# Kernel optimization log

Hardware: AMD Instinct MI355X
Metric: run time of the kernel (lower is better)

Reference implementation:

```python
import math
import jax
import jax.numpy as jnp
from jax import lax
import numpy as np

D_MODEL = 1024
BATCH = 16
SEQ = 256
DEPTH = 4
DEC_BATCH = 4
DEC_SEQ = 2048
PAST_LEN = 256

GRID_W = 64
ROPE_BASE = 10000.0
EPS = 1e-6
Q_BLOCK = 128
CHUNK = 128
D_FF = 4 * D_MODEL
N_MOD = 6

H_A = 4
NOPE_A = 64
ROPE_A = 32
V_A = 64
Q_RANK = 256
KV_RANK = 128
H_B = 4
DH_B = 32
H_C = 8
P_C = 64
N_C = 64
G_C = 2
CONV_K = 5
D_INNER = H_C * P_C
CONV_DIM = D_INNER + 2 * G_C * N_C

SPLIT_SIZES = (Q_RANK, KV_RANK, ROPE_A, H_B * 2 * DH_B, H_B * 2 * DH_B, H_B * 2 * DH_B, D_INNER, CONV_DIM, 2 * H_C)
D_IN_PROJ = sum(SPLIT_SIZES)
MIX_WIDTH = H_A * V_A + H_B * 2 * DH_B + D_INNER


def rmsnorm(x, g):
    xf = x.astype(jnp.float32)
    y = xf * lax.rsqrt(jnp.mean(xf * xf, axis=-1, keepdims=True) + EPS)
    return (y * g.astype(jnp.float32)).astype(x.dtype)


def grid_angles(n_tok, rot_dim):
    n_rows = n_tok // GRID_W
    rows = jnp.repeat(jnp.arange(n_rows, dtype=jnp.float32), GRID_W)
    cols = jnp.tile(jnp.arange(GRID_W, dtype=jnp.float32), n_rows)
    half = rot_dim // 2
    freqs = ROPE_BASE ** (-jnp.arange(0, half, 2, dtype=jnp.float32) / half)
    return rows[:, None] * freqs, cols[:, None] * freqs


def axial_rope(x, ang_r, ang_c):
    half = x.shape[-1] // 2
    extra = (1,) * (x.ndim - 3)

    def rot(xa, ang):
        m = xa.shape[-1] // 2
        cos = jnp.cos(ang).reshape(ang.shape[0], *extra, m)
        sin = jnp.sin(ang).reshape(ang.shape[0], *extra, m)
        x1 = xa[..., :m].astype(jnp.float32)
        x2 = xa[..., m:].astype(jnp.float32)
        return jnp.concatenate([x1 * cos - x2 * sin, x2 * cos + x1 * sin], axis=-1)

    out = jnp.concatenate([rot(x[..., :half], ang_r), rot(x[..., half:], ang_c)], axis=-1)
    return out.astype(x.dtype)


def to_query_blocks(q):
    b, n = q.shape[:2]
    return jnp.moveaxis(q.reshape(b, n // Q_BLOCK, Q_BLOCK, *q.shape[2:]), 1, 0)


def from_query_blocks(o):
    nb, b = o.shape[:2]
    return jnp.moveaxis(o, 0, 1).reshape(b, nb * Q_BLOCK, *o.shape[3:])


def softmax_attention(q, k, v):
    scale = q.shape[-1] ** -0.5
    kf = k.astype(jnp.float32)
    vf = v.astype(jnp.float32)

    def one_block(qb):
        s = jnp.einsum('bqhd,bkhd->bhqk', qb.astype(jnp.float32), kf) * scale
        p = jax.nn.softmax(s, axis=-1)
        return jnp.einsum('bhqk,bkhd->bqhd', p, vf)

    return from_query_blocks(lax.map(one_block, to_query_blocks(q))).astype(v.dtype)


def differential_attention(q, k, v, lam):
    scale = q.shape[-1] ** -0.5
    kf = k.astype(jnp.float32)
    vf = v.astype(jnp.float32)

    def one_block(qb):
        s = jnp.einsum('bqhmd,bkhmd->bmhqk', qb.astype(jnp.float32), kf) * scale
        p = jax.nn.softmax(s, axis=-1)
        w = p[:, 0] - lam * p[:, 1]
        return jnp.einsum('bhqk,bkhd->bqhd', w, vf)

    return from_query_blocks(lax.map(one_block, to_query_blocks(q))).astype(v.dtype)


def diff_lambda(p, layer):
    lam_init = 0.8 - 0.6 * math.exp(-0.3 * layer)
    lq1 = p['diff_lq1'].astype(jnp.float32)
    lk1 = p['diff_lk1'].astype(jnp.float32)
    lq2 = p['diff_lq2'].astype(jnp.float32)
    lk2 = p['diff_lk2'].astype(jnp.float32)
    lam = jnp.exp(jnp.sum(lq1 * lk1)) - jnp.exp(jnp.sum(lq2 * lk2)) + lam_init
    return lam, lam_init


def ssd_scan(x, dt, a_neg, b_in, c_in, h0):
    bsz, n = x.shape[:2]
    nc = n // CHUNK
    rep = H_C // G_C
    xc = x.astype(jnp.float32).reshape(bsz, nc, CHUNK, H_C, P_C)
    bc = jnp.repeat(b_in.astype(jnp.float32), rep, axis=2).reshape(bsz, nc, CHUNK, H_C, N_C)
    cc = jnp.repeat(c_in.astype(jnp.float32), rep, axis=2).reshape(bsz, nc, CHUNK, H_C, N_C)
    dtc = dt.reshape(bsz, nc, CHUNK, H_C)
    a_cum = jnp.cumsum(dtc * a_neg, axis=2)
    seg = a_cum[:, :, :, None, :] - a_cum[:, :, None, :, :]
    lower = jnp.tril(jnp.ones((CHUNK, CHUNK), dtype=bool))[:, :, None]
    decay_in = jnp.exp(jnp.where(lower, seg, -jnp.inf))
    scores = jnp.einsum('bcihn,bcjhn->bcijh', cc, bc) * decay_in
    y_diag = jnp.einsum('bcijh,bcjh,bcjhp->bcihp', scores, dtc, xc)
    decay_end = jnp.exp(a_cum[:, :, -1:, :] - a_cum)
    states = jnp.einsum('bcjhn,bcjh,bcjhp->bchpn', bc, decay_end * dtc, xc)
    chunk_decay = jnp.exp(a_cum[:, :, -1, :])

    def step(h, inp):
        dec, st = inp
        return dec[:, :, None, None] * h + st, h

    h_final, h_prev = lax.scan(step, h0.astype(jnp.float32),
                               (jnp.moveaxis(chunk_decay, 1, 0), jnp.moveaxis(states, 1, 0)))
    h_prev = jnp.moveaxis(h_prev, 0, 1)
    y_off = jnp.einsum('bcihn,bchpn->bcihp', cc, h_prev) * jnp.exp(a_cum)[..., None]
    return (y_diag + y_off).reshape(bsz, n, H_C, P_C), h_final


def dwconv(u, w, bias):
    out = lax.conv_general_dilated(u, w[:, None, :].astype(u.dtype), window_strides=(1,),
                                   padding=[(CONV_K // 2, CONV_K // 2)],
                                   dimension_numbers=('NWC', 'WIO', 'NWC'),
                                   feature_group_count=u.shape[-1])
    return out + bias


def ssm_mixer(z, xbc, dt_raw, p, h0):
    bsz, n = z.shape[:2]
    xbc = jax.nn.silu(dwconv(xbc, p['ssm_conv_w'], p['ssm_conv_b']))
    xs, b_in, c_in = jnp.split(xbc, [D_INNER, D_INNER + G_C * N_C], axis=-1)
    xs = xs.reshape(bsz, n, H_C, P_C)
    b_in = b_in.reshape(bsz, n, G_C, N_C)
    c_in = c_in.reshape(bsz, n, G_C, N_C)
    dt = jax.nn.softplus(dt_raw.astype(jnp.float32).reshape(bsz, n, 2, H_C)
                         + p['ssm_dt_bias'].astype(jnp.float32))
    a_neg = -jnp.exp(p['ssm_A_log'].astype(jnp.float32))
    y_f, h_f = ssd_scan(xs, dt[:, :, 0], a_neg[0], b_in, c_in, h0[:, 0])
    y_b, h_b = ssd_scan(xs[:, ::-1], dt[:, ::-1, 1], a_neg[1], b_in[:, ::-1], c_in[:, ::-1], h0[:, 1])
    y = y_f + y_b[:, ::-1] + p['ssm_D'].astype(jnp.float32)[:, None] * xs.astype(jnp.float32)
    y = y.reshape(bsz, n, D_INNER) * jax.nn.silu(z.astype(jnp.float32))
    y = rmsnorm(y, p['ssm_norm_g']).astype(z.dtype)
    return y, jnp.stack([h_f, h_b], axis=1)


def mla_expand(ckv, krope, p):
    bsz, n = ckv.shape[:2]
    kv = (ckv @ p['w_ukv']).reshape(bsz, n, H_A, NOPE_A + V_A)
    k_nope, v = kv[..., :NOPE_A], kv[..., NOPE_A:]
    k_rope = jnp.broadcast_to(krope[:, :, None, :], (bsz, n, H_A, ROPE_A))
    k = rmsnorm(jnp.concatenate([k_nope, k_rope], axis=-1), p['mla_qk_norm_k'])
    return k, v


def rope_tail(x, ang_r, ang_c):
    return jnp.concatenate([x[..., :NOPE_A], axial_rope(x[..., NOPE_A:], ang_r, ang_c)], axis=-1)


def mixing_sublayer(h, p, layer, ctx):
    bsz, n, _ = h.shape
    offs = np.cumsum(SPLIT_SIZES)[:-1].tolist()
    cq, ckv, krope, dq, dk, dv, z, xbc, dt_raw = jnp.split(h @ p['w_in'], offs, axis=-1)
    q_a = (rmsnorm(cq, p['mla_q_norm_g']) @ p['w_uq']).reshape(bsz, n, H_A, NOPE_A + ROPE_A)
    q_a = rmsnorm(q_a, p['mla_qk_norm_q'])
    ckv = rmsnorm(ckv, p['mla_kv_norm_g'])
    k_a, v_a = mla_expand(ckv, krope, p)
    q_d = rmsnorm(dq.reshape(bsz, n, H_B, 2, DH_B), p['diff_q_norm_g'])
    k_d = rmsnorm(dk.reshape(bsz, n, H_B, 2, DH_B), p['diff_k_norm_g'])
    v_d = dv.reshape(bsz, n, H_B, 2 * DH_B)
    if ctx is None:
        ctx_out = (ckv, krope, k_d.reshape(bsz, n, H_B, 2 * DH_B), v_d)
        h0 = jnp.zeros((bsz, 2, H_C, P_C, N_C), jnp.float32)
    else:
        ckv_c, krope_c, kd_c, vd_c, h0 = ctx
        ang_r, ang_c = grid_angles(n, ROPE_A)
        q_a = rope_tail(q_a, ang_r, ang_c)
        k_a = rope_tail(k_a, ang_r, ang_c)
        q_d = axial_rope(q_d, ang_r, ang_c)
        k_d = axial_rope(k_d, ang_r, ang_c)
        k_ac, v_ac = mla_expand(ckv_c, krope_c, p)
        k_a = jnp.concatenate([k_ac, k_a], axis=1)
        v_a = jnp.concatenate([v_ac, v_a], axis=1)
        k_d = jnp.concatenate([kd_c.reshape(bsz, -1, H_B, 2, DH_B), k_d], axis=1)
        v_d = jnp.concatenate([vd_c, v_d], axis=1)
        ctx_out = None
    o_a = softmax_attention(q_a, k_a, v_a).reshape(bsz, n, H_A * V_A)
    lam, lam_init = diff_lambda(p, layer)
    o_d = differential_attention(q_d, k_d, v_d, lam)
    o_d = (rmsnorm(o_d, p['diff_subln_g']) * (1.0 - lam_init)).reshape(bsz, n, H_B * 2 * DH_B)
    o_c, h_last = ssm_mixer(z, xbc, dt_raw, p, h0)
    out = jnp.concatenate([o_a, o_d, o_c], axis=-1) @ p['w_out']
    if ctx is None:
        return out, (ctx_out[0], ctx_out[1], ctx_out[2], ctx_out[3], h_last)
    return out, None


def trunk_layer(x, mod, p, layer, ctx):
    shift1, scale1, gate1, shift2, scale2, gate2 = jnp.split(mod, N_MOD, axis=-1)
    h = rmsnorm(x, p['norm1_g']) * (1.0 + scale1) + shift1
    mix, ctx_out = mixing_sublayer(h, p, layer, ctx)
    x = x + gate1 * mix
    h = rmsnorm(x, p['norm2_g']) * (1.0 + scale2) + shift2
    u = jnp.square(jax.nn.relu(h @ p['w_ff1']))
    x = x + gate2 * (u @ p['w_ff2'])
    return x, ctx_out


def setup_inputs(seed: int = 0) -> dict:
    key = jax.random.key(seed)
    ks = iter(jax.random.split(key, 40))

    def nrm(shape, scale):
        return jax.random.normal(next(ks), shape, jnp.float32) * scale

    def gain(shape):
        return 1.0 + 0.02 * jax.random.normal(next(ks), shape, jnp.float32)

    dt0 = jnp.exp(jax.random.uniform(next(ks), (DEPTH, 2, H_C), jnp.float32,
                                     minval=math.log(1e-3), maxval=math.log(1e-1)))
    return {
        'x_prompt': nrm((BATCH, SEQ, D_MODEL), 1.0),
        'x_sample': nrm((DEC_BATCH, DEC_SEQ, D_MODEL), 1.0),
        'cache_mla_ckv': nrm((DEC_BATCH, DEPTH, PAST_LEN, KV_RANK), 1.0),
# ... rest of the reference not shown
```

## Files before the change

### kernel.hip

```cpp
#include <hip/hip_runtime.h>
#include <hip/hip_cooperative_groups.h>
#include <stdint.h>
#include <stdio.h>
namespace cg = cooperative_groups;

#ifndef MULTI_LAUNCH
#define MULTI_LAUNCH 0
#endif

#define DI __device__ __forceinline__
#define LAS __attribute__((address_space(3)))
typedef unsigned short bf16_t;
typedef short bf16x8 __attribute__((ext_vector_type(8)));
typedef short s16x4 __attribute__((ext_vector_type(4)));
typedef float f32x16 __attribute__((ext_vector_type(16)));
typedef float f32x4 __attribute__((ext_vector_type(4)));
typedef unsigned u32x4 __attribute__((ext_vector_type(4)));
typedef unsigned u32x2 __attribute__((ext_vector_type(2)));
#define MFMA32(a, b, c) __builtin_amdgcn_mfma_f32_32x32x16_bf16((a), (b), (c), 0, 0, 0)

constexpr int D = 1024, TP = 4096, TS = 8192, T = 12288, DEPTH = 4, PAST = 256;
constexpr int NPROJ = 2480, NPROJP = 2560, DFF = 4096;
constexpr int NKEY = 4096 + 4 * 2304;
constexpr int C_CQ = 0, C_CKV = 256, C_KR = 384, C_DQ = 416, C_DK = 672, C_DV = 928, C_Z = 1184, C_XBC = 1696, C_DT = 2464;
// ... 117 lines not shown
    }
  }
  __syncthreads();
}

constexpr int HALF_LDS = 75776;
constexpr int LDS_BYTES = 2 * HALF_LDS;
constexpr int PITCH64 = 144;
constexpr int PITCH128 = 272;
constexpr int PITCH96 = 208;

DI void transpose_tile4(const float* src, int K, int N, bf16_t* dst, int t0, int ncols, char* lds) {
  float* tile = (float*)lds;
  const int tid = get_tid4();
  f32x4 v[4][4];
#pragma unroll
  for (int q = 0; q < 4; ++q) {
    const int k0 = ((t0 + q) / ncols) * 64, n0 = ((t0 + q) % ncols) * 64;
#pragma unroll
    for (int i = 0; i < 4; ++i) {
      const int r = (tid >> 4) + 16 * i, c4 = (tid & 15) * 4;
      v[q][i] = (f32x4){0.f, 0.f, 0.f, 0.f};
      if (n0 + c4 < N) v[q][i] = *(const f32x4*)(src + (size_t)(k0 + r) * N + n0 + c4);
    }
  }
  __syncthreads();
#pragma unroll
  for (int q = 0; q < 4; ++q)
#pragma unroll
    for (int i = 0; i < 4; ++i) {
      const int r = (tid >> 4) + 16 * i, c4 = (tid & 15) * 4;
      float* t = tile + q * (64 * 65) + r * 65 + c4;
      t[0] = v[q][i][0]; t[1] = v[q][i][1]; t[2] = v[q][i][2]; t[3] = v[q][i][3];
    }
  __syncthreads();
#pragma unroll
  for (int q = 0; q < 4; ++q) {
    const int k0 = ((t0 + q) / ncols) * 64, n0 = ((t0 + q) % ncols) * 64;
    const float* tq = tile + q * (64 * 65);
#pragma unroll
    for (int i = 0; i < 2; ++i) {
      const int n = (tid >> 3) + 32 * i, kc = (tid & 7) * 8;
      u32x4 w;
      w[0] = pk2(tq[(kc + 0) * 65 + n], tq[(kc + 1) * 65 + n]);
      w[1] = pk2(tq[(kc + 2) * 65 + n], tq[(kc + 3) * 65 + n]);
      w[2] = pk2(tq[(kc + 4) * 65 + n], tq[(kc + 5) * 65 + n]);
      w[3] = pk2(tq[(kc + 6) * 65 + n], tq[(kc + 7) * 65 + n]);
      *(u32x4*)(dst + (size_t)(n0 + n) * K + k0 + kc) = w;
    }
  }
}

DI void mod_item(const Params& p, int item, char* lds) {
  float* sc = (float*)lds;
  float* red = sc + 5 * 1024;
  const int tid = get_tid4(), lane = tid & 63, w = tid >> 6;
  const int l = item / 96, j0 = (item % 96) * 64;
  __syncthreads();
  for (int i = tid; i < 5 * 1024; i += 256) {
    const int r = i >> 10, k = i & 1023;
    const float v = (r == 0) ? p.in[8][k] : p.in[7][(r - 1) * 1024 + k];
    sc[i] = v / (1.f + __expf(-v));
  }
  __syncthreads();
  const float* W = p.in[11] + (size_t)l * 1024 * 6144 + j0 + lane;
  float a0 = 0.f, a1 = 0.f, a2 = 0.f, a3 = 0.f, a4 = 0.f;
  const int kb = w * 256;
#pragma unroll 32
  for (int k = 0; k < 256; ++k) {
    const float wv = W[(size_t)(kb + k) * 6144];
    a0 += sc[kb + k] * wv; a1 += sc[1024 + kb + k] * wv; a2 += sc[2048 + kb + k] * wv; a3 += sc[3072 + kb + k] * wv; a4 += sc[4096 + kb + k] * wv;
  }
  red[(w * 5 + 0) * 64 + lane] = a0; red[(w * 5 + 1) * 64 + lane] = a1; red[(w * 5 + 2) * 64 + lane] = a2;
  red[(w * 5 + 3) * 64 + lane] = a3; red[(w * 5 + 4) * 64 + lane] = a4;
  __syncthreads();
  for (int i = tid; i < 320; i += 256) {
    const int r = i / 64, c = i % 64;
    const float s = red[(0 * 5 + r) * 64 + c] + red[(1 * 5 + r) * 64 + c] + red[(2 * 5 + r) * 64 + c] + red[(3 * 5 + r) * 64 + c];
    float* mod = (float*)(p.ws + OFF_MOD);
    mod[((size_t)l * 5 + r) * 6144 + j0 + c] = s + p.in[12][(size_t)l * 6144 + j0 + c];
  }
}

constexpr int TR_N_IN = 16 * 40 / 4, TR_N_OUT = 16 * 16 / 4, TR_N_F1 = 16 * 64 / 4, TR_N_F2 = 64 * 16 / 4, TR_N_UQ = 4 * 6 / 4, TR_N_UKV = 2 * 8 / 4;
constexpr int TR_PER_L = TR_N_IN + TR_N_OUT + TR_N_F1 + TR_N_F2 + TR_N_UQ + TR_N_UKV;
DI void tr_item(const Params& p, int it, char* lds) {
  const int l = it / TR_PER_L; int r = it % TR_PER_L;
  if (r < TR_N_IN) { transpose_tile4(p.in[13] + (size_t)l * 1024 * NPROJ, 1024, NPROJ, (bf16_t*)(p.ws + OFF_WIN) + (size_t)l * NPROJP * 1024, r * 4, 40, lds); return; }
  r -= TR_N_IN;
  if (r < TR_N_OUT) { transpose_tile4(p.in[14] + (size_t)l * 1024 * 1024, 1024, 1024, (bf16_t*)(p.ws + OFF_WOUT) + (size_t)l * 1024 * 1024, r * 4, 16, lds); return; }
  r -= TR_N_OUT;
  if (r < TR_N_F1) { transpose_tile4(p.in[34] + (size_t)l * 1024 * 4096, 1024, 4096, (bf16_t*)(p.ws + OFF_WFF1) + (size_t)l * 4096 * 1024, r * 4, 64, lds); return; }
  r -= TR_N_F1;
  if (r < TR_N_F2) { transpose_tile4(p.in[35] + (size_t)l * 4096 * 1024, 4096, 1024, (bf16_t*)(p.ws + OFF_WFF2) + (size_t)l * 1024 * 4096, r * 4, 16, lds); return; }
  r -= TR_N_F2;
  if (r < TR_N_UQ) { transpose_tile4(p.in[17] + (size_t)l * 256 * 384, 256, 384, (bf16_t*)(p.ws + OFF_WUQ) + (size_t)l * 384 * 256, r * 4, 6, lds); return; }
  r -= TR_N_UQ;
  transpose_tile4(p.in[18] + (size_t)l * 128 * 512, 128, 512, (bf16_t*)(p.ws + OFF_WUKV) + (size_t)l * 512 * 128, r * 4, 8, lds);
}
DI void setup_phase(const Params& p, char* lds) {
  constexpr int N_TR = TR_PER_L, N_MOD = 384, N_ROPE = 64;
  static_assert((N_MOD + N_TR) % 2 == 0, "pairing");
  if (blockIdx.x == 0 && get_tid() < 4) {
    const int l = get_tid();
    float d1 = 0.f, d2 = 0.f;
    for (int k = 0; k < 32; ++k) { d1 += p.in[23][l * 32 + k] * p.in[24][l * 32 + k]; d2 += p.in[25][l * 32 + k] * p.in[26][l * 32 + k]; }
    const float lam_init = 0.8f - 0.6f * expf(-0.3f * (float)l);
    float* lamp = (float*)(p.ws + OFF_LAM);
    lamp[l * 2] = expf(d1) - expf(d2) + lam_init; lamp[l * 2 + 1] = lam_init;
  }
  const int hb = get_hb();
  lds += hb * HALF_LDS;
  for (int pair = blockIdx.x; pair < (N_MOD + N_TR) / 2; pair += gridDim.x) {
    const int item = pair * 2 + hb;
    if (item < N_MOD) { mod_item(p, item, lds); continue; }
    tr_item(p, item - N_MOD, lds);
  }
  for (int it = blockIdx.x; it < N_ROPE; it += gridDim.x) {
    {
      const int idx = it * 512 + get_tid();
      const int pos = idx >> 4, j = idx & 15;
      const float fr = __builtin_amdgcn_exp2f(-(float)(j & 7) * (13.287712379549449f / 8.f));
      const float base = (j < 8) ? (float)(pos >> 6) : (float)(pos & 63);
      float rev = base * fr * 0.15915494309189535f;
      rev -= floorf(rev);
      float* tab = (float*)(p.ws + OFF_ROPE);
      tab[idx * 2 + 0] = __builtin_amdgcn_cosf(rev);
      tab[idx * 2 + 1] = __builtin_amdgcn_sinf(rev);
    }
  }
}

DI const float* x_row_in(const Params& p, int l, int m) {
  if (l == 0) return m < TP ? p.in[0] + (size_t)m * D : p.in[1] + (size_t)(m - TP) * D;
  return p.out + (size_t)m * D;
}
DI void norm_phase(const Params& p, int l, int which) {
  const int tid = get_tid(), lane = tid & 63, w = tid >> 6;
  const float* g = p.in[which == 0 ? 9 : 10] + (size_t)l * D;
  const float* modl = (const float*)(p.ws + OFF_MOD) + (size_t)l * 5 * 6144;
  bf16_t* hbuf = (bf16_t*)(p.ws + OFF_HBUF);
  constexpr int RW = 6;
  for (int item = blockIdx.x; item < T / (8 * RW); item += gridDim.x) {
    const int m0 = item * 8 * RW + w * RW;
    f32x4 v[RW][4];
#pragma unroll
    for (int rr = 0; rr < RW; ++rr) {
      if (which == 0 && l == 0) {
        const float* x = x_row_in(p, 0, m0 + rr);
#pragma unroll
        for (int i = 0; i < 4; ++i) v[rr][i] = *(const f32x4*)(x + i * 256 + lane * 4);
      } else {
        const bf16_t* x = (const bf16_t*)(p.ws + OFF_XB) + (size_t)(m0 + rr) * D;
#pragma unroll
        for (int i = 0; i < 4; ++i) { const u32x2 r = *(const u32x2*)(x + i * 256 + lane * 4); v[rr][i] = (f32x4){bflo(r[0]), bfhi(r[0]), bflo(r[1]), bfhi(r[1])}; }
      }
    }
    f32x4 gg[4];
#pragma unroll
    for (int i = 0; i < 4; ++i) gg[i] = *(const f32x4*)(g + i * 256 + lane * 4);
#pragma unroll
    for (int rr = 0; rr < RW; ++rr) {
      const int m = m0 + rr;
      const float* mod = modl + (size_t)modrow_of(m) * 6144 + (which == 0 ? 0 : 3072);
      float ss = 0.f;
#pragma unroll
      for (int i = 0; i < 4; ++i) ss += v[rr][i][0] * v[rr][i][0] + v[rr][i][1] * v[rr][i][1] + v[rr][i][2] * v[rr][i][2] + v[rr][i][3] * v[rr][i][3];
      ss = wave_sum(ss);
      const float rstd = rsqrtf(ss * (1.f / D) + EPS);
#pragma unroll
      for (int i = 0; i < 4; ++i) {
        const int c = i * 256 + lane * 4;
        const f32x4 sh = *(const f32x4*)(mod + c), scl = *(const f32x4*)(mod + 1024 + c);
        float o[4];
#pragma unroll
        for (int e = 0; e < 4; ++e) o[e] = v[rr][i][e] * rstd * gg[i][e] * (1.f + scl[e]) + sh[e];
        u32x2 wv; wv[0] = pk2(o[0], o[1]); wv[1] = pk2(o[2], o[3]);
        *(u32x2*)(hbuf + (size_t)m * D + c) = wv;
      }
    }
  }
}

DI int lds_byte2(int r, int c) { const int st = (r >> 4) * 2 + (c >> 5), ob = (r & 15) * 64 + (c & 31) * 2; return st * 1024 + (ob ^ (((ob >> 9) & 1) << 5)); }
DI void stage_rc2(int b, int& R, int& C) { const int st = b >> 10, sb = b & 1023, swz = sb ^ (((sb >> 9) & 1) << 5); R = (st >> 1) * 16 + swz / 64; C = (st & 1) * 32 + (swz % 64) / 2; }
#define WAIT_V0() asm volatile("s_waitcnt vmcnt(0)" ::: "memory")
DI bool unit_next(int vb, int i, int nM, int nN, int& pm, int& pn) {
  const int nwg = nM * nN;
  const long L = (long)i * gridDim.x + vb; if (L >= nwg) return false;
  int wgid = (int)L; { const int q = nwg / 8, r = nwg % 8, xcd = wgid % 8, off = wgid / 8; wgid = (xcd < r ? xcd * (q + 1) : r * (q + 1) + (xcd - r) * q) + off; }
  const int nig = 8 * nN, gid = wgid / nig, fm = gid * 8, gsz = (nM - fm) < 8 ? (nM - fm) : 8;
  pm = fm + ((wgid % nig) % gsz); pn = (wgid % nig) / gsz; return true;
}
template <int BM, class Epi>
DI void gemm_phase(const bf16_t* __restrict__ A, int lda, const bf16_t* __restrict__ Bt, int ldb, int K, int nM, int nN, char* shm, int vb, Epi epi) {
  constexpr int BK = 64, TILE_B = 256 * BK * 2, GL = 4, STAGE_B = 2 * TILE_B, GLA = BM / 64, MB = BM / 32;
  const int tid = get_tid(), wid = tid >> 6, lane = tid & 63, wr = wid >> 2, wc = wid & 3, fr = lane & 15, fq = lane >> 4;
  int sR[GL], sC[GL];
#pragma unroll
  for (int i = 0; i < GL; ++i) stage_rc2(wid * 1024 + i * 8192 + lane * 16, sR[i], sC[i]);
#define SA_(b) (shm + (b) * STAGE_B)
#define SB_(b) (shm + (b) * STAGE_B + TILE_B)
#define GLDS_STAGE(buf, Ab_, Bb_, kt) do { _Pragma("unroll") for (int i = 0; i < GL; ++i) { \
    if (i < GLA) __builtin_amdgcn_global_load_lds((const unsigned*)((Ab_) + (size_t)sR[i] * lda + (kt) * BK + sC[i]), (LAS unsigned*)(SA_(buf) + wid * 1024 + i * 8192), 16, 0, 0); \
    __builtin_amdgcn_global_load_lds((const unsigned*)((Bb_) + (size_t)sR[i] * ldb + (kt) * BK + sC[i]), (LAS unsigned*)(SB_(buf) + wid * 1024 + i * 8192), 16, 0, 0); } } while (0)
  int pm, pn;
  if (!unit_next(vb, 0, nM, nN, pm, pn)) return;
  const int nt = K / BK;
  GLDS_STAGE(0, A + (size_t)pm * BM * lda, Bt + (size_t)pn * 256 * ldb, 0);
#pragma unroll 1
  for (int ui = 0;; ++ui) {
    int npm = 0, npn = 0;
    const bool hn = unit_next(vb, ui + 1, nM, nN, npm, npn);
    f32x4 acc[MB][4];
#pragma unroll
    for (int m = 0; m < MB; ++m)
#pragma unroll
      for (int n = 0; n < 4; ++n) acc[m][n] = (f32x4){0.f, 0.f, 0.f, 0.f};
    WAIT_V0(); __syncthreads();
#pragma unroll 1
    for (int t = 0; t < nt; ++t) {
      const int cur = t & 1;
      {
        const bool last = t + 1 >= nt;
        if (!last || hn) {
          const bf16_t* Ab = A + (size_t)(last ? npm : pm) * BM * lda + (last ? 0 : (t + 1) * BK);
          const bf16_t* Bb = Bt + (size_t)(last ? npn : pn) * 256 * ldb + (last ? 0 : (t + 1) * BK);
          GLDS_STAGE(cur ^ 1, Ab, Bb, 0);
        }
      }
      if constexpr (BM == 192) {
        bf16x8 At[2][MB], Bf[2][4];
#pragma unroll
        for (int ks = 0; ks < 2; ++ks) {
#pragma unroll
          for (int n = 0; n < 4; ++n) Bf[ks][n] = *(const bf16x8*)(SB_(cur) + lds_byte2(wc * 64 + n * 16 + fr, ks * 32 + fq * 8));
#pragma unroll
          for (int m = 0; m < MB; ++m) At[ks][m] = *(const bf16x8*)(SA_(cur) + lds_byte2(wr * (BM / 2) + m * 16 + fr, ks * 32 + fq * 8));
          __builtin_amdgcn_sched_barrier(0);
        }
#pragma unroll
        for (int ks = 0; ks < 2; ++ks) {
#pragma unroll
          for (int m = 0; m < MB; ++m)
#pragma unroll
            for (int n = 0; n < 4; ++n) acc[m][n] = __builtin_amdgcn_mfma_f32_16x16x32_bf16(Bf[ks][n], At[ks][m], acc[m][n], 0, 0, 0);
          __builtin_amdgcn_sched_barrier(0);
        }
      } else {
#pragma unroll
        for (int ks = 0; ks < 2; ++ks) {
          bf16x8 At[MB], Bf[4];
#pragma unroll
          for (int n = 0; n < 4; ++n) Bf[n] = *(const bf16x8*)(SB_(cur) + lds_byte2(wc * 64 + n * 16 + fr, ks * 32 + fq * 8));
#pragma unroll
          for (int m = 0; m < MB; ++m) At[m] = *(const bf16x8*)(SA_(cur) + lds_byte2(wr * (BM / 2) + m * 16 + fr, ks * 32 + fq * 8));
          __builtin_amdgcn_sched_barrier(0);
#pragma unroll
          for (int m = 0; m < MB; ++m)
#pragma unroll
            for (int n = 0; n < 4; ++n) acc[m][n] = __builtin_amdgcn_mfma_f32_16x16x32_bf16(Bf[n], At[m], acc[m][n], 0, 0, 0);
          __builtin_amdgcn_sched_barrier(0);
        }
      }
      if (t + 1 < nt) { WAIT_V0(); __syncthreads(); }
    }
    const int brow = pm * BM, bcol = pn * 256;
    if constexpr (Epi::PRELOAD) {
      u32x2 xr[MB][4];
#pragma unroll
      for (int m = 0; m < MB; ++m)
#pragma unroll
        for (int n = 0; n < 4; ++n) xr[m][n] = epi.preload(brow + wr * (BM / 2) + m * 16 + fr, bcol + wc * 64 + n * 16 + fq * 4);
#pragma unroll
      for (int m = 0; m < MB; ++m)
#pragma unroll
        for (int n = 0; n < 4; ++n) epi(brow + wr * (BM / 2) + m * 16 + fr, bcol + wc * 64 + n * 16 + fq * 4, acc[m][n], xr[m][n]);
    } else {
#pragma unroll
      for (int m = 0; m < MB; ++m)
#pragma unroll
        for (int n = 0; n < 4; ++n) epi(brow + wr * (BM / 2) + m * 16 + fr, bcol + wc * 64 + n * 16 + fq * 4, acc[m][n]);
    }
    if (!hn) break;
    pm = npm; pn = npn;
  }
  __syncthreads();
#undef SA_
#undef SB_
#undef GLDS_STAGE
}

struct EpiInProj {
  static constexpr bool PRELOAD = false;
  bf16_t* proj; float* dt;
  DI void operator()(int m, int n, const f32x4& v) const {
    u32x2 o; o[0] = pk2(v[0], v[1]); o[1] = pk2(v[2], v[3]);
    *(u32x2*)(proj + (size_t)m * NPROJP + n) = o;
    if (n >= C_DT && n < NPROJ) *(f32x4*)(dt + (size_t)m * 16 + (n - C_DT)) = v;
  }
};
struct EpiResid {
  static constexpr bool PRELOAD = true;
  const float* xin_p; const float* xin_s;
  bf16_t* xb; float* xout_f;
  const float* gate;
  DI u32x2 preload(int m, int n) const { return xin_p ? (u32x2){0u, 0u} : *(const u32x2*)(xb + (size_t)m * D + n); }
  DI void operator()(int m, int n, const f32x4& v, const u32x2& r) const {
    const f32x4 g = *(const f32x4*)(gate + (size_t)modrow_of(m) * 6144 + n);
    f32x4 x0;
    if (xin_p) { const float* xi = (m < TP) ? xin_p + (size_t)m * D : xin_s + (size_t)(m - TP) * D; x0 = *(const f32x4*)(xi + n); }
    else x0 = (f32x4){bflo(r[0]), bfhi(r[0]), bflo(r[1]), bfhi(r[1])};
    const f32x4 x1 = x0 + g * v;
    if (xout_f) *(f32x4*)(xout_f + (size_t)m * D + n) = x1;
    else { u32x2 o; o[0] = pk2(x1[0], x1[1]); o[1] = pk2(x1[2], x1[3]); *(u32x2*)(xb + (size_t)m * D + n) = o; }
  }
};
struct EpiFF1 {
  static constexpr bool PRELOAD = false;
  bf16_t* u;
  DI void operator()(int m, int n, const f32x4& v) const {
    float r[4];
#pragma unroll
    for (int e = 0; e < 4; ++e) { const float t = v[e] > 0.f ? v[e] : 0.f; r[e] = t * t; }
    u32x2 o; o[0] = pk2(r[0], r[1]); o[1] = pk2(r[2], r[3]);
    *(u32x2*)(u + (size_t)m * DFF + n) = o;
  }
};

DI void rope_block(f32x16& v, const float* tab, int pos, int half) {
  const float* t = tab + (size_t)pos * 32;
#pragma unroll
  for (int q = 0; q < 2; ++q)
#pragma unroll
    for (int r = 0; r < 4; ++r) {
      const int fi = q * 8 + r + 4 * half;
      const float c = t[fi * 2], s = t[fi * 2 + 1];
      const float x1 = v[q * 8 + r], x2 = v[q * 8 + r + 4];
      v[q * 8 + r] = x1 * c - x2 * s;
      v[q * 8 + r + 4] = x2 * c + x1 * s;
    }
}
DI void store_block_bf16(bf16_t* dst, const f32x16& v, int half) {
#pragma unroll
  for (int q = 0; q < 4; ++q) {
    u32x2 wv; wv[0] = pk2(v[4 * q], v[4 * q + 1]); wv[1] = pk2(v[4 * q + 2], v[4 * q + 3]);
    *(u32x2*)(dst + 8 * q + 4 * half) = wv;
  }
}
DI f32x16 gain_block(const float* g, int half) {
  f32x16 o;
#pragma unroll
  for (int q = 0; q < 4; ++q) { const f32x4 v = *(const f32x4*)(g + 8 * q + 4 * half); o[4 * q] = v[0]; o[4 * q + 1] = v[1]; o[4 * q + 2] = v[2]; o[4 * q + 3] = v[3]; }
  return o;
}
DI float sumsq16(const f32x16& v) { float s = 0.f;
#pragma unroll
  for (int i = 0; i < 16; ++i) s += v[i] * v[i];
  return s; }

DI void mla_q_item(const Params& p, int l, int item4, char* lds) {
  const int item = item4 >> 2, head0 = item4 & 3;
  const int lane = get_tid() & 63, w = get_tid() >> 6, l32 = lane & 31, half = lane >> 5;
  {
    const bf16_t* Wg = (const bf16_t*)(p.ws + OFF_WUQ) + ((size_t)l * 384 + head0 * 96) * 256;
    u32x4 t[6];
#pragma unroll
    for (int i = 0; i < 6; ++i) { const int c = get_tid() + 512 * i; t[i] = *(const u32x4*)(Wg + (size_t)(c >> 5) * 256 + (c & 31) * 8); }
    __syncthreads();
#pragma unroll
    for (int i = 0; i < 6; ++i) { const int c = get_tid() + 512 * i; *(u32x4*)(lds + (c >> 5) * 528 + (c & 31) * 16) = t[i]; }
    if (get_tid() < 64) *(f32x4*)(lds + 50688 + get_tid() * 16) = *(const f32x4*)(p.in[15] + (size_t)l * 256 + get_tid() * 4);
  }
  const int tok = item * 256 + w * 32 + l32;
  const bf16_t* proj = (const bf16_t*)(p.ws + OFF_PROJ) + (size_t)tok * NPROJP + C_CQ;
  const float* gq = p.in[15] + (size_t)l * 256;
  float ss = 0.f;
  u32x4 raw[16];
#pragma unroll
  for (int s = 0; s < 16; ++s) raw[s] = *(const u32x4*)(proj + 16 * s + 8 * half);
#pragma unroll
  for (int s = 0; s < 16; ++s) {
#pragma unroll
    for (int e = 0; e < 4; ++e) { const float a = bflo(raw[s][e]), b = bfhi(raw[s][e]); ss += a * a + b * b; }
  }
  ss += xor32(ss);
  const float rstd = rsqrtf(ss * (1.f / 256.f) + EPS);
  __syncthreads();
  bf16x8 fr[16];
#pragma unroll
  for (int s = 0; s < 16; ++s) {
    const f32x4 g0 = *(const f32x4*)(lds + 50688 + (16 * s + 8 * half) * 4), g1 = *(const f32x4*)(lds + 50688 + (16 * s + 8 * half + 4) * 4);
    u32x4 o;
    o[0] = pk2(bflo(raw[s][0]) * rstd * g0[0], bfhi(raw[s][0]) * rstd * g0[1]);
    o[1] = pk2(bflo(raw[s][1]) * rstd * g0[2], bfhi(raw[s][1]) * rstd * g0[3]);
    o[2] = pk2(bflo(raw[s][2]) * rstd * g1[0], bfhi(raw[s][2]) * rstd * g1[1]);
    o[3] = pk2(bflo(raw[s][3]) * rstd * g1[2], bfhi(raw[s][3]) * rstd * g1[3]);
    fr[s] = __builtin_bit_cast(bf16x8, o);
  }
  const bf16_t* W = (const bf16_t*)(p.ws + OFF_WUQ) + (size_t)l * 384 * 256;
  const float* gqk = p.in[19] + (size_t)l * 96;
  const float* tab = (const float*)(p.ws + OFF_ROPE);
  const bool rope = tok >= TP;
  const int pos = rope ? ((tok - TP) & 2047) : 0;
  const float qscale = 0.10206207261596577f * 1.4426950408889634f;
  bf16_t* qa = (bf16_t*)(p.ws + OFF_QA) + (size_t)tok * 384;
#pragma unroll 1
  for (int head = head0; head < head0 + 1; ++head) {
    f32x16 acc[3];
// ... 786 lines not shown
        for (int s = 0; s < 2; ++s) {
          u32x4 pf; pf[0] = pk2(S[kb][8 * s], S[kb][8 * s + 1]); pf[1] = pk2(S[kb][8 * s + 2], S[kb][8 * s + 3]); pf[2] = pk2(S[kb][8 * s + 4], S[kb][8 * s + 5]); pf[3] = pk2(S[kb][8 * s + 6], S[kb][8 * s + 7]);
          const bf16x8 pfr = __builtin_bit_cast(bf16x8, pf);
#pragma unroll
          for (int dvb = 0; dvb < 2; ++dvb) {
            const char* va = Vs + cur * VT + (dvb * 32 + l32) * PITCH64 + (kb * 32 + 16 * s + 4 * half) * 2;
            u32x4 av; const u32x2 lo = *(const u32x2*)va, hi = *(const u32x2*)(va + 16);
            av[0] = lo[0]; av[1] = lo[1]; av[2] = hi[0]; av[3] = hi[1];
            O[dvb] = MFMA32(__builtin_bit_cast(bf16x8, av), pfr, O[dvb]);
          }
        }
      if (t + 1 < nt) lstore(cur ^ 1);
      __syncthreads();
    }
    lsum += xor32(lsum);
    const float coef = (mp == 0) ? 1.f / lsum : -lam / lsum;
#pragma unroll
    for (int dvb = 0; dvb < 2; ++dvb)
#pragma unroll
      for (int r = 0; r < 16; ++r) R[dvb][r] += O[dvb][r] * coef;
  }
  {
    constexpr int XO = 32768;
    float* xo = (float*)(lds + XO);
    if (hbk == 1) {
#pragma unroll
      for (int dvb = 0; dvb < 2; ++dvb)
#pragma unroll
        for (int r = 0; r < 16; ++r) xo[((w * 2 + dvb) * 16 + r) * 64 + lane] = R[dvb][r];
    }
    __syncthreads();
    if (hbk == 1) return;
    const float* xi = (const float*)(lds_blk + HALF_LDS + XO);
#pragma unroll
    for (int dvb = 0; dvb < 2; ++dvb)
#pragma unroll
      for (int r = 0; r < 16; ++r) R[dvb][r] += xi[((w * 2 + dvb) * 16 + r) * 64 + lane];
  }
  float ss = sumsq16(R[0]) + sumsq16(R[1]);
  ss += xor32(ss);
  const float rstd = rsqrtf(ss * (1.f / 64.f) + EPS) * (1.f - lam_init);
  const float* gs = p.in[27] + (size_t)l * 64;
  bf16_t* mix = (bf16_t*)(p.ws + OFF_MIX) + (size_t)tok * 1024 + 256 + head * 64;
#pragma unroll
  for (int dvb = 0; dvb < 2; ++dvb) {
    { const f32x16 gb = gain_block(gs + dvb * 32, half);
#pragma unroll
      for (int r = 0; r < 16; ++r) R[dvb][r] *= rstd * gb[r]; }
    store_block_bf16(mix + dvb * 32, R[dvb], half);
  }
}

DI void run_phase(const Params& p, int ph, char* lds, int* s_item, int vb) {
#ifdef ONLY_SUB
  const int l = (ph - 1) / 10, sub = ONLY_SUB;
  if (ONLY_SUB == 10) { setup_phase(p, lds); return; }
#else
  if (ph == 0) { setup_phase(p, lds); return; }
  const int l = (ph - 1) / 10, sub = (ph - 1) % 10;
#endif
  const float* modl = (const float*)(p.ws + OFF_MOD) + (size_t)l * 5 * 6144;
  switch (sub) {
    case 0: norm_phase(p, l, 0); break;
    case 1: {
      EpiInProj epi{(bf16_t*)(p.ws + OFF_PROJ), (float*)(p.ws + OFF_DT)};
      const bf16_t* A = (const bf16_t*)(p.ws + OFF_HBUF);
      const bf16_t* Bt = (const bf16_t*)(p.ws + OFF_WIN) + (size_t)l * NPROJP * 1024;
      gemm_phase<256>(A, 1024, Bt, 1024, 1024, 48, 10, lds, vb, epi);
    } break;
    case 2: prep_phase(p, l, lds); break;
    case 3: {
      const int hb = get_hb();
      for (int pair = blockIdx.x; pair < NCHUNK * 4; pair += gridDim.x) ssd_states_item(p, l, pair * 2 + hb, lds + hb * HALF_LDS);
    } break;
    case 4: ssd_scan_phase(p, l); break;
    case 5: {
      unsigned* ctr = (unsigned*)(p.ws + OFF_CTR) + l;
      const int hb = get_hb();
      for (;;) {
        __syncthreads();
        if (threadIdx.x == 0) *s_item = (int)atomicAdd(ctr, 1u);
        __syncthreads();
        const int it = *s_item;
        const int n_tail = (l + 1 < DEPTH) ? TR_PER_L / 2 : 0;
        if (it >= 672 + n_tail) break;
        if (it >= 672) { tr_item(p, (l + 1) * TR_PER_L + (it - 672) * 2 + hb, lds + hb * HALF_LDS); continue; }
        if (it < 96) ssd_y_item(p, l, it, lds);
        else if (it < 224) attn_mla_item(p, (it - 96) * 2 + hb, lds + hb * HALF_LDS);
        else if (it < 480) attn_diff_item(p, l, it - 224, lds);
        else if (it < 544) attn_mla_item(p, 256 + (it - 480) * 2 + hb, lds + hb * HALF_LDS);
        else attn_diff_item(p, l, 256 + (it - 544), lds);
      }
    } break;
    case 6: {
      EpiResid epi{l == 0 ? p.in[0] : nullptr, l == 0 ? p.in[1] : nullptr, (bf16_t*)(p.ws + OFF_XB), nullptr, modl + 2048};
      const bf16_t* A = (const bf16_t*)(p.ws + OFF_MIX);
      const bf16_t* Bt = (const bf16_t*)(p.ws + OFF_WOUT) + (size_t)l * 1024 * 1024;
      gemm_phase<192>(A, 1024, Bt, 1024, 1024, 64, 4, lds, vb, epi);
    } break;
    case 7: norm_phase(p, l, 1); break;
    case 8: {
      EpiFF1 epi{(bf16_t*)(p.ws + OFF_UBUF)};
      const bf16_t* A = (const bf16_t*)(p.ws + OFF_HBUF);
      const bf16_t* Bt = (const bf16_t*)(p.ws + OFF_WFF1) + (size_t)l * 4096 * 1024;
      gemm_phase<256>(A, 1024, Bt, 1024, 1024, 48, 16, lds, vb, epi);
    } break;
    case 9: {
      EpiResid epi{nullptr, nullptr, (bf16_t*)(p.ws + OFF_XB), l == DEPTH - 1 ? p.out : nullptr, modl + 5120};
      const bf16_t* A = (const bf16_t*)(p.ws + OFF_UBUF);
      const bf16_t* Bt = (const bf16_t*)(p.ws + OFF_WFF2) + (size_t)l * 1024 * 4096;
      gemm_phase<192>(A, 4096, Bt, 4096, 4096, 64, 4, lds, vb, epi);
    } break;
  }
}

constexpr int N_PHASES = 1 + 10 * DEPTH;

__global__ void __launch_bounds__(512, 2) fwd_megakernel(Params p) {
  __shared__ __attribute__((aligned(1024))) char lds[LDS_BYTES + 64];
  uint4& xb_words = *(uint4*)(lds + LDS_BYTES);
  int* s_item = (int*)(lds + LDS_BYTES + 16);
  if (p.ph_end - p.ph_begin == 1) { run_phase(p, p.ph_begin, lds, s_item, blockIdx.x); return; }
  if (p.ph_begin < 0) { cg::this_grid().sync(); return; }
  if (threadIdx.x == 0) xb_words = make_uint4(0u, 0u, 0u, 0u);
  __syncthreads();
  XcdBarrier b = xcd_barrier_post((unsigned*)(p.ws + OFF_BAR), (volatile LAS unsigned*)&xb_words);
  unsigned* xrank = (unsigned*)(p.ws + OFF_XRANK);
  if (threadIdx.x == 0) s_item[1] = (int)atomicAdd(&xrank[b.x], 1u);
  int vb = blockIdx.x;
  for (int ph = p.ph_begin; ph < p.ph_end; ++ph) {
    run_phase(p, ph, lds, s_item, vb);
    if (ph + 1 < p.ph_end) xcd_barrier(b);
    if (ph == p.ph_begin) {
      bool ok = (gridDim.x % 8) == 0;
      for (int j = 0; j < 16; ++j) { const unsigned c = xb_ld(&xrank[j]); ok = ok && (j < 8 ? c == gridDim.x / 8 : c == 0u); }
      vb = ok ? s_item[1] * 8 + (int)b.x : (int)blockIdx.x;
    }
  }
}

extern "C" void kernel_launch(void* const* d_in, const int* in_sizes, int n_in, void* d_out, int out_size, void* d_ws, size_t ws_size, hipStream_t stream) {
  static int grid_blocks = 0;
  if (!grid_blocks) {
    int dev = 0, cus = 0, per_cu = 0;
    (void)hipGetDevice(&dev);
    (void)hipDeviceGetAttribute(&cus, hipDeviceAttributeMultiprocessorCount, dev);
    (void)hipOccupancyMaxActiveBlocksPerMultiprocessor(&per_cu, fwd_megakernel, 512, 0);
    if (per_cu > 1) per_cu = 1;
    if (per_cu < 1) per_cu = 1;
    grid_blocks = cus * per_cu;
  }
  Params p{};
  for (int i = 0; i < 36; ++i) p.in[i] = (const float*)d_in[i];
  p.out = (float*)d_out;
  p.ws = (char*)d_ws;
  (void)hipMemsetAsync(d_ws, 0, 16384, stream);
#if MULTI_LAUNCH
  for (int ph = 0; ph < N_PHASES; ++ph) {
    p.ph_begin = ph; p.ph_end = ph + 1;
    hipLaunchKernelGGL(fwd_megakernel, dim3(grid_blocks), dim3(512), 0, stream, p);
  }
#else
  p.ph_begin = 0; p.ph_end = N_PHASES;
  void* args[] = {&p};
  hipError_t e = hipLaunchCooperativeKernel((void*)fwd_megakernel, dim3(grid_blocks), dim3(512), args, 0, stream);
  if (e != hipSuccess) fprintf(stderr, "cooperative launch failed: %s (grid %d)\n", hipGetErrorString(e), grid_blocks);
#endif
}
```

Measured before the change: 2.768 ms.

## Permute B rows in GEMM staging for 8-wide epilogue stores; move all weight transposes to setup

The GEMM now loads B-tile rows in a permuted order so each lane's two adjacent 16-column accumulator fragments cover 8 contiguous output columns. The epilogues can then issue 128-bit stores and preloads instead of 64-bit ones. LDS fragment addresses are precomputed as fixed offsets rather than recomputed through the swizzle function. Weight transposes for all layers move from the attention-phase tail of each layer into the setup phase, which lengthens setup and removes the overlap with attention work.

```diff
diff --git a/kernel.hip b/kernel.hip
--- a/kernel.hip
+++ b/kernel.hip
@@ -223,24 +223,10 @@
   }
 }
 
-constexpr int TR_N_IN = 16 * 40 / 4, TR_N_OUT = 16 * 16 / 4, TR_N_F1 = 16 * 64 / 4, TR_N_F2 = 64 * 16 / 4, TR_N_UQ = 4 * 6 / 4, TR_N_UKV = 2 * 8 / 4;
-constexpr int TR_PER_L = TR_N_IN + TR_N_OUT + TR_N_F1 + TR_N_F2 + TR_N_UQ + TR_N_UKV;
-DI void tr_item(const Params& p, int it, char* lds) {
-  const int l = it / TR_PER_L; int r = it % TR_PER_L;
-  if (r < TR_N_IN) { transpose_tile4(p.in[13] + (size_t)l * 1024 * NPROJ, 1024, NPROJ, (bf16_t*)(p.ws + OFF_WIN) + (size_t)l * NPROJP * 1024, r * 4, 40, lds); return; }
-  r -= TR_N_IN;
-  if (r < TR_N_OUT) { transpose_tile4(p.in[14] + (size_t)l * 1024 * 1024, 1024, 1024, (bf16_t*)(p.ws + OFF_WOUT) + (size_t)l * 1024 * 1024, r * 4, 16, lds); return; }
-  r -= TR_N_OUT;
-  if (r < TR_N_F1) { transpose_tile4(p.in[34] + (size_t)l * 1024 * 4096, 1024, 4096, (bf16_t*)(p.ws + OFF_WFF1) + (size_t)l * 4096 * 1024, r * 4, 64, lds); return; }
-  r -= TR_N_F1;
-  if (r < TR_N_F2) { transpose_tile4(p.in[35] + (size_t)l * 4096 * 1024, 4096, 1024, (bf16_t*)(p.ws + OFF_WFF2) + (size_t)l * 1024 * 4096, r * 4, 16, lds); return; }
-  r -= TR_N_F2;
-  if (r < TR_N_UQ) { transpose_tile4(p.in[17] + (size_t)l * 256 * 384, 256, 384, (bf16_t*)(p.ws + OFF_WUQ) + (size_t)l * 384 * 256, r * 4, 6, lds); return; }
-  r -= TR_N_UQ;
-  transpose_tile4(p.in[18] + (size_t)l * 128 * 512, 128, 512, (bf16_t*)(p.ws + OFF_WUKV) + (size_t)l * 512 * 128, r * 4, 8, lds);
-}
 DI void setup_phase(const Params& p, char* lds) {
-  constexpr int N_TR = TR_PER_L, N_MOD = 384, N_ROPE = 64;
+  constexpr int N_IN = 16 * 40 / 4, N_OUT = 16 * 16 / 4, N_F1 = 16 * 64 / 4, N_F2 = 64 * 16 / 4, N_UQ = 4 * 6 / 4, N_UKV = 2 * 8 / 4;
+  constexpr int PER_L = N_IN + N_OUT + N_F1 + N_F2 + N_UQ + N_UKV;
+  constexpr int N_TR = PER_L * 4, N_MOD = 384, N_ROPE = 64;
   static_assert((N_MOD + N_TR) % 2 == 0, "pairing");
   if (blockIdx.x == 0 && get_tid() < 4) {
     const int l = get_tid();
@@ -255,7 +241,21 @@
   for (int pair = blockIdx.x; pair < (N_MOD + N_TR) / 2; pair += gridDim.x) {
     const int item = pair * 2 + hb;
     if (item < N_MOD) { mod_item(p, item, lds); continue; }
-    tr_item(p, item - N_MOD, lds);
+    int it = item - N_MOD;
+    {
+      const int l = it / PER_L; int r = it % PER_L;
+      if (r < N_IN) { transpose_tile4(p.in[13] + (size_t)l * 1024 * NPROJ, 1024, NPROJ, (bf16_t*)(p.ws + OFF_WIN) + (size_t)l * NPROJP * 1024, r * 4, 40, lds); continue; }
+      r -= N_IN;
+      if (r < N_OUT) { transpose_tile4(p.in[14] + (size_t)l * 1024 * 1024, 1024, 1024, (bf16_t*)(p.ws + OFF_WOUT) + (size_t)l * 1024 * 1024, r * 4, 16, lds); continue; }
+      r -= N_OUT;
+      if (r < N_F1) { transpose_tile4(p.in[34] + (size_t)l * 1024 * 4096, 1024, 4096, (bf16_t*)(p.ws + OFF_WFF1) + (size_t)l * 4096 * 1024, r * 4, 64, lds); continue; }
+      r -= N_F1;
+      if (r < N_F2) { transpose_tile4(p.in[35] + (size_t)l * 4096 * 1024, 4096, 1024, (bf16_t*)(p.ws + OFF_WFF2) + (size_t)l * 1024 * 4096, r * 4, 16, lds); continue; }
+      r -= N_F2;
+      if (r < N_UQ) { transpose_tile4(p.in[17] + (size_t)l * 256 * 384, 256, 384, (bf16_t*)(p.ws + OFF_WUQ) + (size_t)l * 384 * 256, r * 4, 6, lds); continue; }
+      r -= N_UQ;
+      transpose_tile4(p.in[18] + (size_t)l * 128 * 512, 128, 512, (bf16_t*)(p.ws + OFF_WUKV) + (size_t)l * 512 * 128, r * 4, 8, lds);
+    }
   }
   for (int it = blockIdx.x; it < N_ROPE; it += gridDim.x) {
     {
@@ -340,11 +340,16 @@
   int sR[GL], sC[GL];
 #pragma unroll
   for (int i = 0; i < GL; ++i) stage_rc2(wid * 1024 + i * 8192 + lane * 16, sR[i], sC[i]);
+  const int lo_ = (fr * 64 + fq * 16) ^ ((fr >> 3) << 5);
+  const int aoff = wr * (BM / 32) * 2048 + lo_, boff = TILE_B + wc * 8192 + lo_;
+  int sRB[GL];
+#pragma unroll
+  for (int i = 0; i < GL; ++i) { const int rho = sR[i] & 31, nn = rho >> 4, ii = rho & 15; sRB[i] = (sR[i] & ~31) + 8 * (ii >> 2) + 4 * nn + (ii & 3); }
 #define SA_(b) (shm + (b) * STAGE_B)
 #define SB_(b) (shm + (b) * STAGE_B + TILE_B)
 #define GLDS_STAGE(buf, Ab_, Bb_, kt) do { _Pragma("unroll") for (int i = 0; i < GL; ++i) { \
     if (i < GLA) __builtin_amdgcn_global_load_lds((const unsigned*)((Ab_) + (size_t)sR[i] * lda + (kt) * BK + sC[i]), (LAS unsigned*)(SA_(buf) + wid * 1024 + i * 8192), 16, 0, 0); \
-    __builtin_amdgcn_global_load_lds((const unsigned*)((Bb_) + (size_t)sR[i] * ldb + (kt) * BK + sC[i]), (LAS unsigned*)(SB_(buf) + wid * 1024 + i * 8192), 16, 0, 0); } } while (0)
+    __builtin_amdgcn_global_load_lds((const unsigned*)((Bb_) + (size_t)sRB[i] * ldb + (kt) * BK + sC[i]), (LAS unsigned*)(SB_(buf) + wid * 1024 + i * 8192), 16, 0, 0); } } while (0)
   int pm, pn;
   if (!unit_next(vb, 0, nM, nN, pm, pn)) return;
   const int nt = K / BK;
@@ -375,9 +380,9 @@
 #pragma unroll
         for (int ks = 0; ks < 2; ++ks) {
 #pragma unroll
-          for (int n = 0; n < 4; ++n) Bf[ks][n] = *(const bf16x8*)(SB_(cur) + lds_byte2(wc * 64 + n * 16 + fr, ks * 32 + fq * 8));
-#pragma unroll
-          for (int m = 0; m < MB; ++m) At[ks][m] = *(const bf16x8*)(SA_(cur) + lds_byte2(wr * (BM / 2) + m * 16 + fr, ks * 32 + fq * 8));
+          for (int n = 0; n < 4; ++n) Bf[ks][n] = *(const bf16x8*)(shm + cur * STAGE_B + boff + (n * 2 + ks) * 1024);
+#pragma unroll
+          for (int m = 0; m < MB; ++m) At[ks][m] = *(const bf16x8*)(shm + cur * STAGE_B + aoff + (m * 2 + ks) * 1024);
           __builtin_amdgcn_sched_barrier(0);
         }
 #pragma unroll
@@ -393,9 +398,9 @@
         for (int ks = 0; ks < 2; ++ks) {
           bf16x8 At[MB], Bf[4];
 #pragma unroll
-          for (int n = 0; n < 4; ++n) Bf[n] = *(const bf16x8*)(SB_(cur) + lds_byte2(wc * 64 + n * 16 + fr, ks * 32 + fq * 8));
-#pragma unroll
-          for (int m = 0; m < MB; ++m) At[m] = *(const bf16x8*)(SA_(cur) + lds_byte2(wr * (BM / 2) + m * 16 + fr, ks * 32 + fq * 8));
+          for (int n = 0; n < 4; ++n) Bf[n] = *(const bf16x8*)(shm + cur * STAGE_B + boff + (n * 2 + ks) * 1024);
+#pragma unroll
+          for (int m = 0; m < MB; ++m) At[m] = *(const bf16x8*)(shm + cur * STAGE_B + aoff + (m * 2 + ks) * 1024);
           __builtin_amdgcn_sched_barrier(0);
 #pragma unroll
           for (int m = 0; m < MB; ++m)
@@ -408,20 +413,20 @@
     }
     const int brow = pm * BM, bcol = pn * 256;
     if constexpr (Epi::PRELOAD) {
-      u32x2 xr[MB][4];
+      u32x4 xr[MB][2];
 #pragma unroll
       for (int m = 0; m < MB; ++m)
 #pragma unroll
-        for (int n = 0; n < 4; ++n) xr[m][n] = epi.preload(brow + wr * (BM / 2) + m * 16 + fr, bcol + wc * 64 + n * 16 + fq * 4);
+        for (int g2 = 0; g2 < 2; ++g2) xr[m][g2] = epi.preload(brow + wr * (BM / 2) + m * 16 + fr, bcol + wc * 64 + g2 * 32 + fq * 8);
 #pragma unroll
       for (int m = 0; m < MB; ++m)
 #pragma unroll
-        for (int n = 0; n < 4; ++n) epi(brow + wr * (BM / 2) + m * 16 + fr, bcol + wc * 64 + n * 16 + fq * 4, acc[m][n], xr[m][n]);
+        for (int g2 = 0; g2 < 2; ++g2) epi(brow + wr * (BM / 2) + m * 16 + fr, bcol + wc * 64 + g2 * 32 + fq * 8, acc[m][2 * g2], acc[m][2 * g2 + 1], xr[m][g2]);
     } else {
 #pragma unroll
       for (int m = 0; m < MB; ++m)
 #pragma unroll
-        for (int n = 0; n < 4; ++n) epi(brow + wr * (BM / 2) + m * 16 + fr, bcol + wc * 64 + n * 16 + fq * 4, acc[m][n]);
+        for (int g2 = 0; g2 < 2; ++g2) epi(brow + wr * (BM / 2) + m * 16 + fr, bcol + wc * 64 + g2 * 32 + fq * 8, acc[m][2 * g2], acc[m][2 * g2 + 1]);
     }
     if (!hn) break;
     pm = npm; pn = npn;
@@ -435,10 +440,10 @@
 struct EpiInProj {
   static constexpr bool PRELOAD = false;
   bf16_t* proj; float* dt;
-  DI void operator()(int m, int n, const f32x4& v) const {
-    u32x2 o; o[0] = pk2(v[0], v[1]); o[1] = pk2(v[2], v[3]);
-    *(u32x2*)(proj + (size_t)m * NPROJP + n) = o;
-    if (n >= C_DT && n < NPROJ) *(f32x4*)(dt + (size_t)m * 16 + (n - C_DT)) = v;
+  DI void operator()(int m, int n, const f32x4& v0, const f32x4& v1) const {
+    u32x4 o; o[0] = pk2(v0[0], v0[1]); o[1] = pk2(v0[2], v0[3]); o[2] = pk2(v1[0], v1[1]); o[3] = pk2(v1[2], v1[3]);
+    *(u32x4*)(proj + (size_t)m * NPROJP + n) = o;
+    if (n >= C_DT && n < NPROJ) { float* d = dt + (size_t)m * 16 + (n - C_DT); *(f32x4*)d = v0; *(f32x4*)(d + 4) = v1; }
   }
 };
 struct EpiResid {
@@ -446,26 +451,27 @@
   const float* xin_p; const float* xin_s;
   bf16_t* xb; float* xout_f;
   const float* gate;
-  DI u32x2 preload(int m, int n) const { return xin_p ? (u32x2){0u, 0u} : *(const u32x2*)(xb + (size_t)m * D + n); }
-  DI void operator()(int m, int n, const f32x4& v, const u32x2& r) const {
-    const f32x4 g = *(const f32x4*)(gate + (size_t)modrow_of(m) * 6144 + n);
-    f32x4 x0;
-    if (xin_p) { const float* xi = (m < TP) ? xin_p + (size_t)m * D : xin_s + (size_t)(m - TP) * D; x0 = *(const f32x4*)(xi + n); }
-    else x0 = (f32x4){bflo(r[0]), bfhi(r[0]), bflo(r[1]), bfhi(r[1])};
-    const f32x4 x1 = x0 + g * v;
-    if (xout_f) *(f32x4*)(xout_f + (size_t)m * D + n) = x1;
-    else { u32x2 o; o[0] = pk2(x1[0], x1[1]); o[1] = pk2(x1[2], x1[3]); *(u32x2*)(xb + (size_t)m * D + n) = o; }
+  DI u32x4 preload(int m, int n) const { return xin_p ? (u32x4){0u, 0u, 0u, 0u} : *(const u32x4*)(xb + (size_t)m * D + n); }
+  DI void operator()(int m, int n, const f32x4& v0, const f32x4& v1, const u32x4& r) const {
+    const float* gp = gate + (size_t)modrow_of(m) * 6144 + n;
+    const f32x4 g0 = *(const f32x4*)gp, g1 = *(const f32x4*)(gp + 4);
+    f32x4 x0, x1;
+    if (xin_p) { const float* xi = ((m < TP) ? xin_p + (size_t)m * D : xin_s + (size_t)(m - TP) * D) + n; x0 = *(const f32x4*)xi; x1 = *(const f32x4*)(xi + 4); }
+    else { x0 = (f32x4){bflo(r[0]), bfhi(r[0]), bflo(r[1]), bfhi(r[1])}; x1 = (f32x4){bflo(r[2]), bfhi(r[2]), bflo(r[3]), bfhi(r[3])}; }
+    const f32x4 y0 = x0 + g0 * v0, y1 = x1 + g1 * v1;
+    if (xout_f) { float* o = xout_f + (size_t)m * D + n; *(f32x4*)o = y0; *(f32x4*)(o + 4) = y1; }
+    else { u32x4 o; o[0] = pk2(y0[0], y0[1]); o[1] = pk2(y0[2], y0[3]); o[2] = pk2(y1[0], y1[1]); o[3] = pk2(y1[2], y1[3]); *(u32x4*)(xb + (size_t)m * D + n) = o; }
   }
 };
 struct EpiFF1 {
   static constexpr bool PRELOAD = false;
   bf16_t* u;
-  DI void operator()(int m, int n, const f32x4& v) const {
-    float r[4];
-#pragma unroll
-    for (int e = 0; e < 4; ++e) { const float t = v[e] > 0.f ? v[e] : 0.f; r[e] = t * t; }
-    u32x2 o; o[0] = pk2(r[0], r[1]); o[1] = pk2(r[2], r[3]);
-    *(u32x2*)(u + (size_t)m * DFF + n) = o;
+  DI void operator()(int m, int n, const f32x4& v0, const f32x4& v1) const {
+    float r[8];
+#pragma unroll
+    for (int e = 0; e < 4; ++e) { const float t0 = v0[e] > 0.f ? v0[e] : 0.f, t1 = v1[e] > 0.f ? v1[e] : 0.f; r[e] = t0 * t0; r[4 + e] = t1 * t1; }
+    u32x4 o; o[0] = pk2(r[0], r[1]); o[1] = pk2(r[2], r[3]); o[2] = pk2(r[4], r[5]); o[3] = pk2(r[6], r[7]);
+    *(u32x4*)(u + (size_t)m * DFF + n) = o;
   }
 };
 
@@ -1418,9 +1424,7 @@
         if (threadIdx.x == 0) *s_item = (int)atomicAdd(ctr, 1u);
         __syncthreads();
         const int it = *s_item;
-        const int n_tail = (l + 1 < DEPTH) ? TR_PER_L / 2 : 0;
-        if (it >= 672 + n_tail) break;
-        if (it >= 672) { tr_item(p, (l + 1) * TR_PER_L + (it - 672) * 2 + hb, lds + hb * HALF_LDS); continue; }
+        if (it >= 672) break;
         if (it < 96) ssd_y_item(p, l, it, lds);
         else if (it < 224) attn_mla_item(p, (it - 96) * 2 + hb, lds + hb * HALF_LDS);
         else if (it < 480) attn_diff_item(p, l, it - 224, lds);
```

Measured after the change: 2.668 ms. 1.04x faster.
